# Kernel optimization log

Measured on AMD Instinct MI355X. Metric: run time of the kernel, lower is better.

The kernel has to match this reference:

```python
"""One inference step of a hybrid flow-matching backbone: interleaved 2-D neighbourhood attention
(layers 0, 2) and Conformer convolution module (layers 1, 3), each followed by a squared-ReLU MLP,
adaLN (shift/scale/gate) conditioning on every sub-layer, and context handled as an un-noised
prefix of the same trunk (same weights, modulated by the learned vector c_ctx).

Inputs:
  x_prompt (BATCH, SEQ, D_MODEL)            context tokens of new requests (group i)
  x_sample (DEC_BATCH, DEC_SEQ, D_MODEL)    noisy latent tokens on a flattened GRID_W-wide grid (group ii)
  cache_k, cache_v (DEC_BATCH, N_ATTN, PAST_LEN, N_HEADS, HEAD_DIM)
                                            cached context keys / values of the attention layers
  c (DEC_BATCH, D_MODEL)                    conditioning vectors of group ii
  c_ctx (D_MODEL,)                          learned conditioning vector of context tokens
  followed by the weights.
Output tuple:
  (y_prompt    (BATCH, SEQ, D_MODEL),
   y_sample    (DEC_BATCH, DEC_SEQ, D_MODEL),
   new_cache_k (BATCH, N_ATTN, SEQ, N_HEADS, HEAD_DIM),
   new_cache_v (BATCH, N_ATTN, SEQ, N_HEADS, HEAD_DIM))
"""
import jax, jax.numpy as jnp
from jax import lax
import numpy as np

D_MODEL = 1024
BATCH = 32
SEQ = 256
DEPTH = 4
DEC_BATCH = 4
DEC_SEQ = 1024
PAST_LEN = 256

GRID_W = 64
N_HEADS = 16
HEAD_DIM = D_MODEL // N_HEADS
WIN_ROWS_MAX = 8
WIN_COLS = 16
Q_COL_BLOCK = WIN_COLS
K_COL_BLOCK = 2 * WIN_COLS
CONV_WIDTH = 31
D_FF = 4 * D_MODEL
N_MIXERS = 2
N_ATTN = (DEPTH + 1) // 2
N_CONV = DEPTH // 2
RMS_EPS = 1e-6
LN_EPS = 1e-5


def rms_norm(x, g):
    xf = x.astype(jnp.float32)
    y = xf * lax.rsqrt(jnp.mean(xf * xf, axis=-1, keepdims=True) + RMS_EPS)
    return (y * g.astype(jnp.float32)).astype(x.dtype)


def layer_norm(x, g, b):
    xf = x.astype(jnp.float32)
    mu = jnp.mean(xf, axis=-1, keepdims=True)
    xc = xf - mu
    y = xc * lax.rsqrt(jnp.mean(xc * xc, axis=-1, keepdims=True) + LN_EPS)
    return (y * g.astype(jnp.float32) + b.astype(jnp.float32)).astype(x.dtype)


def adaln(cond, w, b):
    m = jax.nn.silu(cond) @ w + b
    return jnp.split(m, 6, axis=-1)


def modulate(h, shift, scale):
    return h * (1 + scale) + shift


def split_heads(x):
    return x.reshape(x.shape[0], x.shape[1], N_HEADS, HEAD_DIM)


def _na_indices(rows):
    """Static gather indices for the clamped 2-D neighbourhood (kr x WIN_COLS window)."""
    kr = min(WIN_ROWS_MAX, rows)
    r = np.arange(rows)
    row_start = np.clip(r - kr // 2, 0, rows - kr)
    row_idx = row_start[:, None] + np.arange(kr)[None, :]
    n_cb = GRID_W // Q_COL_BLOCK
    cb = np.arange(n_cb)
    kcol_start = np.clip(cb * Q_COL_BLOCK - WIN_COLS // 2, 0, GRID_W - K_COL_BLOCK)
    col_idx = kcol_start[:, None] + np.arange(K_COL_BLOCK)[None, :]
    qcol = cb[:, None] * Q_COL_BLOCK + np.arange(Q_COL_BLOCK)[None, :]
    win_start = np.clip(qcol - WIN_COLS // 2, 0, GRID_W - WIN_COLS)
    kc = col_idx[:, None, :]
    col_valid = (kc >= win_start[..., None]) & (kc < win_start[..., None] + WIN_COLS)
    mask = np.broadcast_to(col_valid[:, :, None, :], (n_cb, Q_COL_BLOCK, kr, K_COL_BLOCK))
    mask = mask.reshape(n_cb, Q_COL_BLOCK, kr * K_COL_BLOCK)
    d_row = row_idx - r[:, None] + (WIN_ROWS_MAX - 1)
    d_col = np.clip(kc - qcol[..., None] + (WIN_COLS - 1), 0, 2 * WIN_COLS - 2)
    return kr, n_cb, row_idx, col_idx, mask, d_row, d_col


def na_context(h, w_qkv, w_o):
    q, k, v = jnp.split(h @ w_qkv, 3, axis=-1)
    q, k, v = split_heads(q), split_heads(k), split_heads(v)
    s = jnp.einsum('bqhd,bkhd->bhqk', q, k).astype(jnp.float32) * (HEAD_DIM ** -0.5)
    p = jax.nn.softmax(s, axis=-1).astype(v.dtype)
    o = jnp.einsum('bhqk,bkhd->bqhd', p, v).reshape(h.shape[0], h.shape[1], D_MODEL)
    return o @ w_o, k, v


def na_latent(h, k_ctx, v_ctx, w_qkv, w_o, rpb):
    b, t = h.shape[0], h.shape[1]
    rows = t // GRID_W
    kr, n_cb, row_idx, col_idx, mask, d_row, d_col = _na_indices(rows)
    q, k, v = jnp.split(h @ w_qkv, 3, axis=-1)
    qg = q.reshape(b, rows, n_cb, Q_COL_BLOCK, N_HEADS, HEAD_DIM)
    kg = k.reshape(b, rows, GRID_W, N_HEADS, HEAD_DIM)
    vg = v.reshape(b, rows, GRID_W, N_HEADS, HEAD_DIM)
    ri = row_idx[:, None, :, None]
    ci = col_idx[None, :, None, :]
    n_loc = kr * K_COL_BLOCK
    kb = kg[:, ri, ci].reshape(b, rows, n_cb, n_loc, N_HEADS, HEAD_DIM)
    vb = vg[:, ri, ci].reshape(b, rows, n_cb, n_loc, N_HEADS, HEAD_DIM)
    rel = rpb[:, d_row[:, None, None, :, None], d_col[None, :, :, None, :]]
    rel = rel.reshape(N_HEADS, rows, n_cb, Q_COL_BLOCK, n_loc).astype(jnp.float32)
    bias = jnp.where(mask, rel, -jnp.inf)
    scale = HEAD_DIM ** -0.5
    s_loc = jnp.einsum('brjqhd,brjkhd->bhrjqk', qg, kb).astype(jnp.float32) * scale + bias[None]
    s_ctx = jnp.einsum('brjqhd,blhd->bhrjql', qg, k_ctx).astype(jnp.float32) * scale
    p = jax.nn.softmax(jnp.concatenate([s_loc, s_ctx], axis=-1), axis=-1).astype(v.dtype)
    o = (jnp.einsum('bhrjqk,brjkhd->brjqhd', p[..., :n_loc], vb)
         + jnp.einsum('bhrjql,blhd->brjqhd', p[..., n_loc:], v_ctx))
    return o.reshape(b, t, D_MODEL) @ w_o


def conv_module(h, w_pw1, w_dw, b_dw, ln_g, ln_b, w_pw2):
    a, g = jnp.split(h @ w_pw1, 2, axis=-1)
    u = a * jax.nn.sigmoid(g)
    u = lax.conv_general_dilated(
        u, w_dw[:, None, :].astype(u.dtype), window_strides=(1,),
        padding=[(CONV_WIDTH // 2, CONV_WIDTH // 2)],
        dimension_numbers=('NWC', 'WIO', 'NWC'), feature_group_count=D_MODEL) + b_dw
    u = jax.nn.silu(layer_norm(u, ln_g, ln_b))
    return u @ w_pw2


def sq_relu_mlp(h, w_up, w_down):
    return jnp.square(jax.nn.relu(h @ w_up)) @ w_down


def setup_inputs(seed: int = 0) -> dict:
    key = jax.random.key(seed)
    ks = jax.random.split(key, 21)
    d = D_MODEL

    def nrm(k, shape, s):
        return jax.random.normal(k, shape, jnp.float32) * s

    return {
        "x_prompt": nrm(ks[0], (BATCH, SEQ, d), 1.0),
        "x_sample": nrm(ks[1], (DEC_BATCH, DEC_SEQ, d), 1.0),
        "cache_k": nrm(ks[2], (DEC_BATCH, N_ATTN, PAST_LEN, N_HEADS, HEAD_DIM), 1.0),
        "cache_v": nrm(ks[3], (DEC_BATCH, N_ATTN, PAST_LEN, N_HEADS, HEAD_DIM), 1.0),
        "c": nrm(ks[4], (DEC_BATCH, d), 1.0),
        "c_ctx": nrm(ks[5], (d,), 1.0),
        "norm_g": 1.0 + nrm(ks[6], (DEPTH, 2, d), 0.02),
        "w_ada": nrm(ks[7], (DEPTH, d, 6 * d), 0.5 * d ** -0.5),
        "b_ada": nrm(ks[8], (DEPTH, 6 * d), 0.01),
        "w_qkv": nrm(ks[9], (N_ATTN, d, 3 * d), d ** -0.5),
        "w_o": nrm(ks[10], (N_ATTN, d, d), d ** -0.5),
        "rpb": nrm(ks[11], (N_ATTN, N_HEADS, 2 * WIN_ROWS_MAX - 1, 2 * WIN_COLS - 1), 0.1),
        "w_pw1": nrm(ks[12], (N_CONV, d, 2 * d), d ** -0.5),
        "w_dw": nrm(ks[13], (N_CONV, CONV_WIDTH, d), CONV_WIDTH ** -0.5),
        "b_dw": nrm(ks[14], (N_CONV, d), 0.01),
        "conv_ln_g": 1.0 + nrm(ks[15], (N_CONV, d), 0.02),
        "conv_ln_b": nrm(ks[16], (N_CONV, d), 0.01),
        "w_pw2": nrm(ks[17], (N_CONV, d, d), d ** -0.5),
        "w_up": nrm(ks[18], (DEPTH, d, D_FF), d ** -0.5),
        "w_down": nrm(ks[19], (DEPTH, D_FF, d), D_FF ** -0.5),
        "final_g": 1.0 + nrm(ks[20], (d,), 0.02),
    }


def reference(x_prompt, x_sample, cache_k, cache_v, c, c_ctx, norm_g, w_ada, b_ada,
              w_qkv, w_o, rpb, w_pw1, w_dw, b_dw, conv_ln_g, conv_ln_b, w_pw2,
              w_up, w_down, final_g):
    xp, xs = x_prompt, x_sample
    new_k, new_v = [], []
    for l in range(DEPTH):
        i = l // N_MIXERS
        sh1c, sc1c, g1c, sh2c, sc2c, g2c = adaln(c_ctx, w_ada[l], b_ada[l])
        sh1, sc1, g1, sh2, sc2, g2 = [m[:, None, :] for m in adaln(c, w_ada[l], b_ada[l])]
        hp = modulate(rms_norm(xp, norm_g[l, 0]), sh1c, sc1c)
        hs = modulate(rms_norm(xs, norm_g[l, 0]), sh1, sc1)
        if l % N_MIXERS == 0:
            yp, kp, vp = na_context(hp, w_qkv[i], w_o[i])
            new_k.append(kp)
            new_v.append(vp)
            ys = na_latent(hs, cache_k[:, i], cache_v[:, i], w_qkv[i], w_o[i], rpb[i])
        else:
            yp = conv_module(hp, w_pw1[i], w_dw[i], b_dw[i], conv_ln_g[i], conv_ln_b[i], w_pw2[i])
            ys = conv_module(hs, w_pw1[i], w_dw[i], b_dw[i], conv_ln_g[i], conv_ln_b[i], w_pw2[i])
        xp = xp + g1c * yp
        xs = xs + g1 * ys
        hp = modulate(rms_norm(xp, norm_g[l, 1]), sh2c, sc2c)
        hs = modulate(rms_norm(xs, norm_g[l, 1]), sh2, sc2)
        xp = xp + g2c * sq_relu_mlp(hp, w_up[l], w_down[l])
        xs = xs + g2 * sq_relu_mlp(hs, w_up[l], w_down[l])
    y_prompt = rms_norm(xp, final_g)
    y_sample = rms_norm(xs, final_g)
    new_cache_k = jnp.stack(new_k, axis=1)
    new_cache_v = jnp.stack(new_v, axis=1)
    return (y_prompt, y_sample, new_cache_k, new_cache_v)
```

## Files before the change

kernel.hip:

```cpp
#define SINGLE_LAUNCH 1
#define UP256 1
#include <hip/hip_runtime.h>
#include <hip/hip_cooperative_groups.h>
#include <cstdio>
#include <cstdint>
#include <cmath>
#include <utility>
namespace cg = cooperative_groups;
namespace pg8 {
#define PG8_LAS __attribute__((address_space(3)))
typedef unsigned short bf16_t;
typedef short bf16x8 __attribute__((ext_vector_type(8)));
typedef float f32x4 __attribute__((ext_vector_type(4)));
typedef unsigned u32x4 __attribute__((ext_vector_type(4)));
constexpr int RM = 192;
constexpr int BM = 256, BK = 64, HALF = 128, HTB = HALF * BK * 2  , STAGE_BYTES = 8 * HTB, NXCD = 8, WGM = 8;

__host__ __device__ __forceinline__ int lds_byte(int r, int c) { const int st = (r >> 4) * 2 + (c >> 5), rr = r & 15, cc = c & 31, ob = rr * 64 + cc * 2; return st * 1024 + (ob ^ (((ob >> 9) & 1) << 5)); }
__host__ __device__ __forceinline__ void stage_rc(int b, int& R, int& C) { const int st = b / 1024, sb = b % 1024, swz = sb ^ (((sb >> 9) & 1) << 5); R = (st >> 1) * 16 + swz / 64; C = (st & 1) * 32 + (swz % 64) / 2; }
__host__ __device__ __forceinline__ int perm32(int rho) { const int n = rho >> 4, i = rho & 15; return 8 * (i >> 2) + 4 * n + (i & 3); }

struct Unit { int pm, pn; };
struct Gemm { const bf16_t* A; const bf16_t* Bt; int M, N, K; };

// ... 516 lines not shown
    { f32x4* z = (f32x4*)(ws + WS_SS); const int NT = G * NTHR; float zf = 0.f; asm volatile("" : "+v"(zf));
      const f32x4 zz = (f32x4){zf, zf, zf, zf}; for (int v = bid * NTHR + tid; v < 9 * M / 4; v += NT) z[v] = zz; }
    __syncthreads();
    { LAS float* sil = (LAS float*)lds; LAS float* red = (LAS float*)(lds + 20480); float* mod = (float*)(ws + WS_MOD);
      for (int k = tid; k < 5 * 1024; k += NTHR) { const int cc = k >> 10, kk = k & 1023; const float v = cc == 0 ? P.c_ctx[kk] : P.c[(cc - 1) * 1024 + kk]; sil[k] = v / (1.f + __expf(-v)); }
      __syncthreads();
      const int kg = tid >> 4, cl = tid & 15; const bool cact = cl < 12;
      for (int item = bid; item < 512; item += G) { const int l = item >> 7, n0 = (item & 127) * 48;
          const float* W = P.w_ada + (size_t)l * D * 6144 + n0 + 4 * cl;
          f32x4 a[5];
#pragma unroll
          for (int cc = 0; cc < 5; ++cc) a[cc] = (f32x4){0.f, 0.f, 0.f, 0.f};
#pragma unroll 4
          for (int kk = 0; kk < 32; ++kk) { const int k = kg * 32 + kk; f32x4 w = (f32x4){0.f, 0.f, 0.f, 0.f}; if (cact) w = __builtin_nontemporal_load((const f32x4*)(W + (size_t)k * 6144));
#pragma unroll
              for (int cc = 0; cc < 5; ++cc) a[cc] += sil[cc * 1024 + k] * w; }
#pragma unroll
          for (int cc = 0; cc < 5; ++cc) *(LAS f32x4*)(red + (kg * 5 + cc) * 64 + 4 * cl) = a[cc];
          __syncthreads();
          if (tid < 320 && (tid & 63) < 48) { const int cc = tid >> 6, n = tid & 63; float s = 0.f;
#pragma unroll 8
              for (int g = 0; g < 32; ++g) s += red[(g * 5 + cc) * 64 + n];
              mod[(size_t)(l * 5 + cc) * 6144 + n0 + n] = s + P.b_ada[l * 6144 + n0 + n]; }
          __syncthreads();
      } }
}

__device__ __forceinline__ void norm_phase(const float* xp, const float* xs, bf16* H, float* yout, const float* g, const float* shift, const float* scale, int gw, int NGW, int lane) {
    f32x4 gv[4];
#pragma unroll
    for (int j = 0; j < 4; ++j) gv[j] = *(const f32x4*)(g + 4 * (lane + 64 * j));
    for (int m = gw; m < M; m += NGW) {
        const float* xrow = m < MP ? xp + (size_t)m * D : xs + (size_t)(m - MP) * D;
        const int cond = m < MP ? 0 : 1 + ((m - MP) >> 10);
        f32x4 v[4]; float ss = 0.f;
#pragma unroll
        for (int j = 0; j < 4; ++j) { v[j] = *(const f32x4*)(xrow + 4 * (lane + 64 * j)); ss += (v[j][0] * v[j][0] + v[j][1] * v[j][1]) + (v[j][2] * v[j][2] + v[j][3] * v[j][3]); }
        const float r = 1.0f / sqrtf(wave_sum(ss, lane) * (1.f / D) + 1e-6f);
        if (yout) {
#pragma unroll
            for (int j = 0; j < 4; ++j) *(f32x4*)(yout + (size_t)m * D + 4 * (lane + 64 * j)) = v[j] * r * gv[j];
        } else {
#pragma unroll
            for (int j = 0; j < 4; ++j) { const f32x4 sc = *(const f32x4*)(scale + cond * 6144 + 4 * (lane + 64 * j)), sh = *(const f32x4*)(shift + cond * 6144 + 4 * (lane + 64 * j));
                const f32x4 h = (v[j] * r * gv[j]) * (1.f + sc) + sh; u32x2 o; o.x = pk2(h[0], h[1]); o.y = pk2(h[2], h[3]);
                *(u32x2*)(H + (size_t)m * D + 4 * (lane + 64 * j)) = o; }
        }
    }
}

template <class F, int... I> __device__ __forceinline__ void sfor_impl(F&& f, std::integer_sequence<int, I...>) { (f(std::integral_constant<int, I>{}), ...); }
template <int N, class F> __device__ __forceinline__ void sfor(F&& f) { sfor_impl(f, std::make_integer_sequence<int, N>{}); }
__device__ __forceinline__ float dpp_add(float v, int ctrl_b1, int ctrl_4e, int dummy) { return v; }
__device__ __forceinline__ float wave_sum_dpp(float v) {
    v += __builtin_bit_cast(float, __builtin_amdgcn_update_dpp(0, __builtin_bit_cast(int, v), 0xB1, 0xf, 0xf, false));
    v += __builtin_bit_cast(float, __builtin_amdgcn_update_dpp(0, __builtin_bit_cast(int, v), 0x4E, 0xf, 0xf, false));
    v += __builtin_bit_cast(float, __builtin_amdgcn_update_dpp(0, __builtin_bit_cast(int, v), 0x141, 0xf, 0xf, false));
    v += __builtin_bit_cast(float, __builtin_amdgcn_update_dpp(0, __builtin_bit_cast(int, v), 0x140, 0xf, 0xf, false));
    const int vi = __builtin_bit_cast(int, v);
    return (__builtin_bit_cast(float, __builtin_amdgcn_readlane(vi, 0)) + __builtin_bit_cast(float, __builtin_amdgcn_readlane(vi, 16))) +
           (__builtin_bit_cast(float, __builtin_amdgcn_readlane(vi, 32)) + __builtin_bit_cast(float, __builtin_amdgcn_readlane(vi, 48)));
}
constexpr int CT = 16, CROWS = CT + 30, CCS = 16, CCH = (CROWS + CCS - 1) / CCS;
__device__ __forceinline__ void conv_phase(const bf16* U, bf16* Vc, const float* wdw, const float* bdw, const float* lng, const float* lnb, LAS unsigned char* lds, int tid, int lane, int wave, int G, int bid) {
    f32x2 w[31];
    sfor<31>([&](auto K) __attribute__((always_inline)) { constexpr int k = decltype(K)::value; w[k] = *(const f32x2*)(wdw + k * D + 2 * tid); });
    const f32x2 bd = *(const f32x2*)(bdw + 2 * tid), lg = *(const f32x2*)(lng + 2 * tid), lb = *(const f32x2*)(lnb + 2 * tid);
    LAS f32x2* part = (LAS f32x2*)lds;
    LAS f32x2* stats = part + 8 * CT;
    for (int unit = bid; unit < M / CT; unit += G) {
        const int m0 = unit * CT, seg = m0 < MP ? 0 : MP, L = m0 < MP ? 256 : 1024, t0 = (m0 - seg) & (L - 1);
        const bf16* Ub = U + (size_t)(m0 - t0) * D + 2 * tid;
        f32x2 acc[CT];
        sfor<CT>([&](auto O) __attribute__((always_inline)) { acc[decltype(O)::value] = bd; });
        sfor<CCH>([&](auto C) __attribute__((always_inline)) { constexpr int c = decltype(C)::value;
            unsigned raw[CCS];
            sfor<CCS>([&](auto I) __attribute__((always_inline)) { constexpr int i = decltype(I)::value, j = c * CCS + i;
                if constexpr (j < CROWS) { const int t = t0 - 15 + j, tc = min(max(t, 0), L - 1);
                    raw[i] = *(const unsigned*)(Ub + (size_t)tc * D); } });
            SB0();
            sfor<CCS>([&](auto I) __attribute__((always_inline)) { constexpr int i = decltype(I)::value, j = c * CCS + i;
                if constexpr (j < CROWS) { const int t = t0 - 15 + j; const unsigned rm = raw[i] & (unsigned)(-(int)((t >= 0) & (t < L))); const f32x2 u = (f32x2){bflo(rm), bfhi(rm)};
                    sfor<31>([&](auto K) __attribute__((always_inline)) { constexpr int k = decltype(K)::value, o = j - k;
                        if constexpr (o >= 0 && o < CT) acc[o] += u * w[k]; }); } });
        });
        sfor<CT>([&](auto O) __attribute__((always_inline)) { constexpr int o = decltype(O)::value;
            const float s = wave_sum_dpp(acc[o].x + acc[o].y), q = wave_sum_dpp(acc[o].x * acc[o].x + acc[o].y * acc[o].y); if (lane == 0) part[wave * CT + o] = (f32x2){s, q}; });
        __syncthreads();
        if (tid < CT) { float s = 0.f, q = 0.f;
#pragma unroll
            for (int wv = 0; wv < 8; ++wv) { const f32x2 p = part[wv * CT + tid]; s += p.x; q += p.y; }
            const float mean = s * (1.f / D), var = fmaxf(q * (1.f / D) - mean * mean, 0.f); stats[tid] = (f32x2){mean, 1.0f / sqrtf(var + 1e-5f)}; }
        __syncthreads();
        sfor<CT>([&](auto O) __attribute__((always_inline)) { constexpr int o = decltype(O)::value;
            const f32x2 st = stats[o]; f32x2 y = (acc[o] - st.x) * st.y * lg + lb;
            y.x = y.x * __builtin_amdgcn_rcpf(1.f + __expf(-y.x)); y.y = y.y * __builtin_amdgcn_rcpf(1.f + __expf(-y.y));
            *(unsigned*)(Vc + (size_t)(m0 + o) * D + 2 * tid) = pk2(y.x, y.y); });
        __syncthreads();
    }
}

__device__ __forceinline__ void final_norm_phase(const bf16* X, float* yout, const float* g, int gw, int NGW, int lane) {
    f32x4 gv[4];
#pragma unroll
    for (int j = 0; j < 4; ++j) gv[j] = *(const f32x4*)(g + 4 * (lane + 64 * j));
    for (int m = gw; m < M; m += NGW) {
        const bf16* xr = X + (size_t)m * D;
        f32x4 v[4]; float sq = 0.f;
#pragma unroll
        for (int j = 0; j < 4; ++j) { const u32x2 w = *(const u32x2*)(xr + 4 * (lane + 64 * j)); v[j] = (f32x4){bflo(w.x), bfhi(w.x), bflo(w.y), bfhi(w.y)};
            sq += (v[j][0] * v[j][0] + v[j][1] * v[j][1]) + (v[j][2] * v[j][2] + v[j][3] * v[j][3]); }
        const float r = 1.0f / sqrtf(wave_sum_dpp(sq) * (1.f / D) + 1e-6f);
#pragma unroll
        for (int j = 0; j < 4; ++j) __builtin_nontemporal_store(v[j] * r * gv[j], (f32x4*)(yout + (size_t)m * D + 4 * (lane + 64 * j)));
    }
}

__device__ __forceinline__ void prep_phase(const float* xp, const float* xs, bf16* H, float* ss0, const float* g, const float* scale, const float* mod, const bf16* Wt, float* shw, int gw, int NGW, int lane) {
    { f32x4 gv[4];
#pragma unroll
      for (int j = 0; j < 4; ++j) gv[j] = *(const f32x4*)(g + 4 * (lane + 64 * j));
      for (int m = gw; m < M; m += NGW) {
          const float* xrow = m < MP ? xp + (size_t)m * D : xs + (size_t)(m - MP) * D;
          const int cond = m < MP ? 0 : 1 + ((m - MP) >> 10);
          f32x4 v[4]; float sq = 0.f;
#pragma unroll
          for (int j = 0; j < 4; ++j) { v[j] = *(const f32x4*)(xrow + 4 * (lane + 64 * j)); sq += (v[j][0] * v[j][0] + v[j][1] * v[j][1]) + (v[j][2] * v[j][2] + v[j][3] * v[j][3]); }
          sq = wave_sum_dpp(sq); if (lane == 0) ss0[m] = sq;
          f32x4 sc[4];
#pragma unroll
          for (int j = 0; j < 4; ++j) sc[j] = *(const f32x4*)(scale + cond * 6144 + 4 * (lane + 64 * j));
#pragma unroll
          for (int j = 0; j < 4; ++j) { const f32x4 h = v[j] * gv[j] * (1.f + sc[j]); u32x2 o; o.x = pk2(h[0], h[1]); o.y = pk2(h[2], h[3]);
              *(u32x2*)(H + (size_t)m * D + 4 * (lane + 64 * j)) = o; }
      } }
    for (int it = gw; it < 4 * 8192; it += NGW) {
        const int l = it >> 13, which = (it >> 12) & 1, n = it & 4095, i = l >> 1; const bool conv = (l & 1) != 0;
        const int N = which ? 4096 : (conv ? 2048 : 3072);
        if (n >= N) continue;
        const bf16* wrow = Wt + (which ? W_UP + (size_t)l * 4 * MEL : (conv ? W_PW1 + (size_t)i * 2 * MEL : W_QKV + (size_t)i * 3 * MEL)) + (size_t)n * D;
        float wv[16];
#pragma unroll
        for (int jj = 0; jj < 4; ++jj) { const u32x2 w = *(const u32x2*)(wrow + 4 * (lane + 64 * jj)); wv[4 * jj] = bflo(w.x); wv[4 * jj + 1] = bfhi(w.x); wv[4 * jj + 2] = bflo(w.y); wv[4 * jj + 3] = bfhi(w.y); }
#pragma unroll
        for (int cond = 0; cond < 5; ++cond) { const float* sh = mod + (size_t)(l * 5 + cond) * 6144 + (which ? 3 : 0) * 1024; float dot = 0.f;
#pragma unroll
            for (int jj = 0; jj < 4; ++jj) { const f32x4 s4 = *(const f32x4*)(sh + 4 * (lane + 64 * jj)); dot += (s4[0] * wv[4 * jj] + s4[1] * wv[4 * jj + 1]) + (s4[2] * wv[4 * jj + 2] + s4[3] * wv[4 * jj + 3]); }
            dot = wave_sum_dpp(dot); if (lane == 0) shw[(size_t)((l * 2 + which) * 5 + cond) * 4096 + n] = dot; }
    }
}

constexpr float SCL = 0.125f * 1.4426950408889634f, LOG2E = 1.4426950408889634f;
__device__ __forceinline__ void vt_write(LAS bf16* Vt, int pitch, int slot, int chunk, u32x4 v) {
    LAS bf16* p = Vt + (8 * chunk) * pitch + slot;
    p[0] = (bf16)(v.x & 0xffffu); p[pitch] = (bf16)(v.x >> 16); p[2 * pitch] = (bf16)(v.y & 0xffffu); p[3 * pitch] = (bf16)(v.y >> 16);
    p[4 * pitch] = (bf16)(v.z & 0xffffu); p[5 * pitch] = (bf16)(v.z >> 16); p[6 * pitch] = (bf16)(v.w & 0xffffu); p[7 * pitch] = (bf16)(v.w >> 16);
}
template <int NB> __device__ __forceinline__ void softmax_part(f32x4 (&s)[NB], float& mx_out, float& sum_out, int lane, float m_floor = -INFINITY) {
    float mx = m_floor;
#pragma unroll
    for (int b = 0; b < NB; ++b) mx = fmaxf(mx, fmaxf(fmaxf(s[b][0], s[b][1]), fmaxf(s[b][2], s[b][3])));
    mx = fmaxf(mx, shx(mx, 16, lane)); mx = fmaxf(mx, shx(mx, 32, lane));
    float sum = 0.f;
#pragma unroll
    for (int b = 0; b < NB; ++b) {
#pragma unroll
        for (int e = 0; e < 4; ++e) { s[b][e] = __builtin_amdgcn_exp2f(s[b][e] - mx); sum += s[b][e]; } }
    sum += shx(sum, 16, lane); sum += shx(sum, 32, lane);
    mx_out = mx; sum_out = sum;
}
__device__ __forceinline__ bf16x8 pack_p(const f32x4& a, const f32x4& b) {
    u32x4 w; w.x = pk2(a[0], a[1]); w.y = pk2(a[2], a[3]); w.z = pk2(b[0], b[1]); w.w = pk2(b[2], b[3]); return __builtin_bit_cast(bf16x8, w);
}
__device__ __forceinline__ bf16x8 vt_read(const LAS bf16* p0, const LAS bf16* p1) {
    const s16x4 a = *(const LAS s16x4*)p0, b = *(const LAS s16x4*)p1; return (bf16x8){a[0], a[1], a[2], a[3], b[0], b[1], b[2], b[3]};
}
__device__ __forceinline__ f32x4 qk_block(const bf16* kp, const bf16x8& qf0, const bf16x8& qf1) {
    const bf16x8 k0 = *(const bf16x8*)kp, k1 = *(const bf16x8*)(kp + 32);
    f32x4 a = __builtin_amdgcn_mfma_f32_16x16x32_bf16(k0, qf0, (f32x4){0.f, 0.f, 0.f, 0.f}, 0, 0, 0);
    return __builtin_amdgcn_mfma_f32_16x16x32_bf16(k1, qf1, a, 0, 0, 0);
}
#define PV16(o, s, SLOT_EXPR, PITCH_) do { _Pragma("unroll") for (int pp = 0; pp < 8; ++pp) { const bf16x8 pf = pack_p(s[2 * pp], s[2 * pp + 1]); const int slot0 = (SLOT_EXPR); \
        _Pragma("unroll") for (int db = 0; db < 4; ++db) { const LAS bf16* vp = Vt + (16 * db + l15) * (PITCH_) + slot0; \
            o[db] = __builtin_amdgcn_mfma_f32_16x16x32_bf16(vt_read(vp, vp + 16), pf, o[db], 0, 0, 0); } } } while (0)

#ifndef CBN
#define CBN 4
#endif
__device__ __forceinline__ void attn_phase(const bf16* Qb, const bf16* Kb, const bf16* Vb, bf16* Ob, const bf16* CK, const bf16* CV, const float* rpb  ,
                                           int li, LAS unsigned char* lds, int tid, int lane, int wave, int G, int bid, int ulo, int uhi) {
    LAS bf16* Vt = (LAS bf16*)lds; LAS float* rpl = (LAS float*)(lds + 110592); LAS unsigned char* Kc = lds + LDS_KC;
    for (int u = bid + ulo; u < uhi; u += G) {
        int lz_ = lane; asm volatile("" : "+v"(lz_));
        const int l15 = lz_ & 15, g = lz_ >> 4;
        if (u < 512) {
            const int b = u >> 4, h = u & 15; constexpr int PITCH = 264;
            const int qrow0 = b * 256 + 32 * wave + l15;
            const bf16x8 qa0 = *(const bf16x8*)(Qb + (size_t)qrow0 * D + h * 64 + 8 * g), qa1 = *(const bf16x8*)(Qb + (size_t)qrow0 * D + h * 64 + 32 + 8 * g);
            const bf16x8 qb0 = *(const bf16x8*)(Qb + (size_t)(qrow0 + 16) * D + h * 64 + 8 * g), qb1 = *(const bf16x8*)(Qb + (size_t)(qrow0 + 16) * D + h * 64 + 32 + 8 * g);
            SB0();
            { int t2 = tid; asm volatile("" : "+v"(t2));
              const int key = t2 & 255, c0 = (t2 >> 8) * 4; const bf16* src = Vb + (size_t)(b * 256 + key) * D + h * 64 + 8 * c0; const bf16* ksrc = Kb + (size_t)(b * 256 + key) * D + h * 64 + 8 * c0;
              u32x4 v[4], kv[4];
#pragma unroll
              for (int c = 0; c < 4; ++c) { v[c] = *(const u32x4*)(src + 8 * c); kv[c] = *(const u32x4*)(ksrc + 8 * c); }
              SB0();
#pragma unroll
              for (int c = 0; c < 4; ++c) *(LAS u32x4*)(Kc + key * 144 + (c0 + c) * 16) = kv[c];
#pragma unroll
              for (int c = 0; c < 4; ++c) vt_write(Vt, PITCH, key, c0 + c, v[c]); }
            __syncthreads();
            SB0();
            f32x4 s0[16], s1[16];
            { const LAS unsigned char* kl = Kc + l15 * 144 + g * 16;
              sfor<16>([&](auto I) __attribute__((always_inline)) { constexpr int kb = decltype(I)::value;
                const bf16x8 k0 = *(const LAS bf16x8*)(kl + kb * (16 * 144)), k1 = *(const LAS bf16x8*)(kl + kb * (16 * 144) + 64);
                f32x4 a = __builtin_amdgcn_mfma_f32_16x16x32_bf16(k0, qa0, (f32x4){0.f, 0.f, 0.f, 0.f}, 0, 0, 0); s0[kb] = __builtin_amdgcn_mfma_f32_16x16x32_bf16(k1, qa1, a, 0, 0, 0) * SCL;
                f32x4 c = __builtin_amdgcn_mfma_f32_16x16x32_bf16(k0, qb0, (f32x4){0.f, 0.f, 0.f, 0.f}, 0, 0, 0); s1[kb] = __builtin_amdgcn_mfma_f32_16x16x32_bf16(k1, qb1, c, 0, 0, 0) * SCL; }); }
            { float mx, sum; softmax_part<16>(s0, mx, sum, lane);
              f32x4 o[4];
#pragma unroll
              for (int db = 0; db < 4; ++db) o[db] = (f32x4){0.f, 0.f, 0.f, 0.f};
              PV16(o, s0, 32 * pp + 4 * g, PITCH);
              const float rl = 1.0f / sum;
#pragma unroll
              for (int db = 0; db < 4; ++db) { const f32x4 ov = o[db] * rl; u32x2 w; w.x = pk2(ov[0], ov[1]); w.y = pk2(ov[2], ov[3]);
                  *(u32x2*)(Ob + (size_t)qrow0 * D + h * 64 + 16 * db + 4 * g) = w; } }
            { float mx, sum; softmax_part<16>(s1, mx, sum, lane);
              f32x4 o[4];
#pragma unroll
              for (int db = 0; db < 4; ++db) o[db] = (f32x4){0.f, 0.f, 0.f, 0.f};
              PV16(o, s1, 32 * pp + 4 * g, PITCH);
              const float rl = 1.0f / sum;
#pragma unroll
              for (int db = 0; db < 4; ++db) { const f32x4 ov = o[db] * rl; u32x2 w; w.x = pk2(ov[0], ov[1]); w.y = pk2(ov[2], ov[3]);
                  *(u32x2*)(Ob + (size_t)(qrow0 + 16) * D + h * 64 + 16 * db + 4 * g) = w; } }
            __syncthreads();
        } else {
            const int ui = u - 512, xcd = ui & 7, idx = (ui >> 3) & 63, uu = (G == 256) ? ((xcd * 8 + (idx >> 3)) << 3) + (idx & 7) : ui;
            const int b = uu >> 7, h = (uu >> 3) & 15, rp = uu & 7, r0 = 2 * rp; constexpr int PITCH = 840;
            const int rs0 = min(max(r0 - 4, 0), 8);
            const size_t tokb = (size_t)MP + (size_t)b * 1024;
            const int r = r0 + (wave >> 2), j = wave & 3, rs = min(max(r - 4, 0), 8), rrel = rs - rs0, kcs = min(max(16 * j - 8, 0), 32);
            const int qcol = 16 * j + l15, wst = min(max(qcol - 8, 0), 48);
            const size_t qtok = tokb + r * 64 + qcol;
            const bf16* kloc = Kb + (tokb + rs * 64 + kcs + l15) * D + h * 64 + 8 * g;
            bf16x8 kf[16][2];
#define LOAD_KLOC(H) sfor<8>([&](auto I) __attribute__((always_inline)) { constexpr int lb = 8 * (H) + decltype(I)::value; const bf16* kp = kloc + (size_t)((lb >> 1) * 64 + 16 * (lb & 1)) * D; kf[lb][0] = *(const bf16x8*)kp; kf[lb][1] = *(const bf16x8*)(kp + 32); })
            LOAD_KLOC(0);
            const bf16x8 qf0 = *(const bf16x8*)(Qb + qtok * D + h * 64 + 8 * g), qf1 = *(const bf16x8*)(Qb + qtok * D + h * 64 + 32 + 8 * g);
            SB0();
            { int t2 = tid; asm volatile("" : "+v"(t2));
              const int slotA = t2, slotB = t2 + NTHR, slotBc = min(slotB, 831);
              const bf16* srcA = (slotA < 576) ? Vb + (tokb + min(rs0 + (slotA >> 6), 15) * 64 + (slotA & 63)) * D + h * 64 : CV + ((size_t)(b * 2 + li) * 256 + (slotA - 576)) * D + h * 64;
              const bf16* srcB = (slotBc < 576) ? Vb + (tokb + min(rs0 + (slotBc >> 6), 15) * 64 + (slotBc & 63)) * D + h * 64 : CV + ((size_t)(b * 2 + li) * 256 + (slotBc - 576)) * D + h * 64;
              const int key = t2 & 255, c0 = (t2 >> 8) * 4; const bf16* ksrc = CK + ((size_t)(b * 2 + li) * 256 + key) * D + h * 64 + 8 * c0;
              u32x4 va[8], vb[8], kv[4];
#pragma unroll
              for (int c = 0; c < 8; ++c) { va[c] = *(const u32x4*)(srcA + 8 * c); vb[c] = *(const u32x4*)(srcB + 8 * c); }
#pragma unroll
              for (int c = 0; c < 4; ++c) kv[c] = *(const u32x4*)(ksrc + 8 * c);
              const float rv = rpb[h * 465 + min(t2, 464)];
              SB0();
#pragma unroll
              for (int c = 0; c < 8; ++c) vt_write(Vt, PITCH, slotA, c, va[c]);
              if (slotB < 832) {
#pragma unroll
                  for (int c = 0; c < 8; ++c) vt_write(Vt, PITCH, slotB, c, vb[c]); }
#pragma unroll
              for (int c = 0; c < 4; ++c) *(LAS u32x4*)(Kc + key * 144 + (c0 + c) * 16) = kv[c];
              if (t2 < 465) rpl[t2] = rv; }
            SB0(); LOAD_KLOC(1); SB0();
            __syncthreads();
            SB0();
            f32x4 o1[4]; float m1, l1, m2, l2;
#pragma unroll
            for (int db = 0; db < 4; ++db) o1[db] = (f32x4){0.f, 0.f, 0.f, 0.f};
            {
                int dcv[8]; unsigned vmask = 0u;
#pragma unroll
                for (int ce = 0; ce < 8; ++ce) { const int kc = kcs + 16 * (ce >> 2) + 4 * g + (ce & 3); vmask |= ((kc >= wst) && (kc < wst + 16)) ? (1u << ce) : 0u; dcv[ce] = min(max(kc - qcol + 15, 0), 30); }
                f32x4 s[16];
#define QK_LOC(H) sfor<8>([&](auto I) __attribute__((always_inline)) { constexpr int lb = 8 * (H) + decltype(I)::value, krow = lb >> 1, ch = lb & 1; \
                    f32x4 a = __builtin_amdgcn_mfma_f32_16x16x32_bf16(kf[lb][0], qf0, (f32x4){0.f, 0.f, 0.f, 0.f}, 0, 0, 0); a = __builtin_amdgcn_mfma_f32_16x16x32_bf16(kf[lb][1], qf1, a, 0, 0, 0); \
                    const LAS float* rp_row = rpl + (rs + krow - r + 7) * 31; float bias[4]; \
                    _Pragma("unroll") for (int e = 0; e < 4; ++e) bias[e] = rp_row[dcv[ch * 4 + e]]; \
                    _Pragma("unroll") for (int e = 0; e < 4; ++e) { const float t = a[e] * SCL + bias[e] * LOG2E; a[e] = ((vmask >> (ch * 4 + e)) & 1u) ? t : -INFINITY; } \
                    s[lb] = a; })
                QK_LOC(0); QK_LOC(1); SB0();
                softmax_part<16>(s, m1, l1, lane);
                PV16(o1, s, (rrel + pp) * 64 + kcs + 4 * g, PITCH);
            }
            SB0();
            {
                f32x4 s[16];
                { const LAS unsigned char* kl = Kc + l15 * 144 + g * 16;
                  sfor<16>([&](auto I) __attribute__((always_inline)) { constexpr int cb = decltype(I)::value;
                    const bf16x8 k0 = *(const LAS bf16x8*)(kl + cb * (16 * 144)), k1 = *(const LAS bf16x8*)(kl + cb * (16 * 144) + 64);
                    f32x4 a = __builtin_amdgcn_mfma_f32_16x16x32_bf16(k0, qf0, (f32x4){0.f, 0.f, 0.f, 0.f}, 0, 0, 0); s[cb] = __builtin_amdgcn_mfma_f32_16x16x32_bf16(k1, qf1, a, 0, 0, 0) * SCL; }); }
                softmax_part<16>(s, m2, l2, lane, m1);
                const float a1 = __builtin_amdgcn_exp2f(m1 - m2);
#pragma unroll
                for (int db = 0; db < 4; ++db) o1[db] = o1[db] * a1;
                l1 = l1 * a1 + l2;
                PV16(o1, s, 576 + 32 * pp + 4 * g, PITCH);
            }
            const float rl = 1.0f / l1;
            int r2_ = r; asm volatile("" : "+s"(r2_));
            const size_t qtok2 = tokb + r2_ * 64 + qcol;
#pragma unroll
            for (int db = 0; db < 4; ++db) { const f32x4 ov = o1[db] * rl; u32x2 w; w.x = pk2(ov[0], ov[1]); w.y = pk2(ov[2], ov[3]);
                *(u32x2*)(Ob + qtok2 * D + h * 64 + 16 * db + 4 * g) = w; }
            __syncthreads();
        }
    }
}

#define RLX_AGENT __ATOMIC_RELAXED, __HIP_MEMORY_SCOPE_AGENT
#define XB_TMO      128
#define XB_XCNT(j)  (256  + 64 * (j))
#define XB_XSUB(j)  (1280 + 64 * (j))
#define XB_XGEN(j)  (2304 + 64 * (j))
#define XB_TOP      3328
#define XB_TOPGEN   3392
#define XCD_BAR_WORDS 3456
#define XB_SPIN_CAP (1u << 18)

__device__ __forceinline__ unsigned xb_ld(unsigned* p)              { return __hip_atomic_load(p, __ATOMIC_RELAXED, __HIP_MEMORY_SCOPE_AGENT); }
__device__ __forceinline__ unsigned xb_add(unsigned* p, unsigned v) { return __hip_atomic_fetch_add(p, v, __ATOMIC_RELAXED, __HIP_MEMORY_SCOPE_AGENT); }
__device__ __forceinline__ unsigned xb_xcc_id() { return (unsigned)__builtin_amdgcn_s_getreg((3 << 11) | 20) & 0xFu; }
#define XB_SPIN(cond, bar) do { unsigned _sp = 0; while (cond) { __builtin_amdgcn_s_sleep(1); \
    if ((++_sp & 255u) == 0u) { if (xb_ld(&(bar)[XB_TMO])) break; if (_sp > XB_SPIN_CAP) { atomicAdd(&(bar)[XB_TMO], 1u); break; } } } } while (0)

struct XcdBarrier {
    unsigned* bar; unsigned x;
    volatile LAS unsigned* st;
};

__device__ __forceinline__ XcdBarrier xcd_barrier_post(unsigned* bar, volatile LAS unsigned* st) {
    XcdBarrier b; b.bar = bar; b.x = xb_xcc_id(); b.st = st;
    if (threadIdx.x == 0) (void)xb_add(&bar[XB_XCNT(b.x)], 1u);
    return b;
}
__device__ __forceinline__ void xcd_barrier_complete(unsigned* bar, unsigned x, unsigned& nloc, unsigned& nx) {
    const unsigned G = gridDim.x * gridDim.y * gridDim.z;
    unsigned sum, cnt, mine, sp = 0u;
    for (;;) {
        sum = 0u; cnt = 0u; mine = 0u;
#pragma unroll
        for (unsigned j = 0; j < 16; ++j) { const unsigned c = xb_ld(&bar[XB_XCNT(j)]); sum += c; cnt += (c > 0u) ? 1u : 0u; mine = (j == x) ? c : mine; }
        if (sum == G) break;
        __builtin_amdgcn_s_sleep(1);
        if ((++sp & 255u) == 0u) { if (xb_ld(&bar[XB_TMO])) break; if (sp > XB_SPIN_CAP) { atomicAdd(&bar[XB_TMO], 1u); break; } }
    }
    nloc = mine > 0u ? mine : 1u; nx = cnt > 0u ? cnt : 1u;
}

__device__ __forceinline__ void xcd_barrier(const XcdBarrier& b) {
    asm volatile("s_waitcnt vmcnt(0)" ::: "memory");
    __syncthreads();
    if (threadIdx.x == 0) {
        unsigned* bar = b.bar;
        __builtin_amdgcn_s_waitcnt(0);
        unsigned nloc = b.st[0], nx = b.st[1];
        if (nloc == 0u) { xcd_barrier_complete(bar, b.x, nloc, nx); b.st[0] = nloc; b.st[1] = nx; }
        const unsigned old = xb_add(&bar[XB_XSUB(b.x)], 1u);
        const unsigned gen = old / nloc;
        if (old + 1u == (gen + 1u) * nloc) {
            __builtin_amdgcn_fence(__ATOMIC_RELEASE, "agent");
            asm volatile("s_waitcnt vmcnt(0)" ::: "memory");
            const unsigned og = xb_add(&bar[XB_TOP], 1u);
            if (og + 1u == (gen + 1u) * nx) xb_add(&bar[XB_TOPGEN], 1u);
            else XB_SPIN(xb_ld(&bar[XB_TOPGEN]) == gen, bar);
            __builtin_amdgcn_fence(__ATOMIC_ACQUIRE, "agent");
            asm volatile("s_waitcnt vmcnt(0)" ::: "memory");
        } else {
            XB_SPIN(xb_ld(&bar[XB_TOPGEN]) == gen, bar);
            __builtin_amdgcn_fence(__ATOMIC_ACQUIRE, "agent");
            asm volatile("s_waitcnt vmcnt(0)" ::: "memory");
        }
    }
    __syncthreads();
}

constexpr int NPH = 2 + 5 * NL + 1;
struct Args { const float* in[21]; float* out; unsigned char* ws; int nprog, pad; int prog[48]; };
typedef const __attribute__((address_space(4))) Args* KArgPtr;
__global__ void __launch_bounds__(NTHR, 2) fwd_kernel(Args a_unused) {
    extern __shared__ __attribute__((aligned(16))) unsigned char lds_raw[];
    LAS unsigned char* lds = (LAS unsigned char*)lds_raw;
    cg::grid_group grid = cg::this_grid();
    const int wave0 = __builtin_amdgcn_readfirstlane((int)threadIdx.x >> 6);
    { volatile LAS unsigned* st0 = (volatile LAS unsigned*)(lds + LDS_ST); if (threadIdx.x < 2) st0[threadIdx.x] = 0u; }
    __syncthreads();
    XcdBarrier xbar; { KArgPtr kpb = (KArgPtr)__builtin_amdgcn_kernarg_segment_ptr(); xbar.bar = (unsigned*)kpb->ws; xbar.x = 0; xbar.st = (volatile LAS unsigned*)(lds + LDS_ST);
        if (blockIdx.x == 0) { for (int wI = threadIdx.x; wI < XCD_BAR_WORDS; wI += NTHR) __hip_atomic_store(xbar.bar + wI, 0u, __ATOMIC_RELAXED, __HIP_MEMORY_SCOPE_AGENT); } }
    int nprog; { KArgPtr kp0 = (KArgPtr)__builtin_amdgcn_kernarg_segment_ptr(); nprog = kp0->nprog; }
    for (int pc = 0; pc < nprog; ++pc) {
        KArgPtr kp = (KArgPtr)__builtin_amdgcn_kernarg_segment_ptr(); asm volatile("" : "+s"(kp));
        int z_ = 0; asm volatile("" : "+s"(z_));
        const int lane_ = (int)__builtin_amdgcn_mbcnt_hi(~0u, __builtin_amdgcn_mbcnt_lo(~0u, (unsigned)z_)); const int tid_ = wave0 * 64 + lane_;
        int bid_ = (int)__builtin_amdgcn_workgroup_id_x(), G_ = (int)gridDim.x; asm volatile("" : "+s"(bid_), "+s"(G_));
        const int pe_ = kp->prog[pc]; const int ph = pe_ & 63, amode = pe_ >> 6;
        const int tid = tid_, lane = lane_, wave = wave0, G = G_, bid = bid_;
        const int gw = bid * NWAVES + wave, NGW = G * NWAVES;
        Ptrs P; P = Ptrs{kp->in[0], kp->in[1], kp->in[2], kp->in[3], kp->in[4], kp->in[5], kp->in[6], kp->in[7], kp->in[8], kp->in[9], kp->in[10], kp->in[11], kp->in[12], kp->in[13], kp->in[14], kp->in[15], kp->in[16], kp->in[17], kp->in[18], kp->in[19], kp->in[20]};
        unsigned char* ws = kp->ws; float* outp = kp->out;
        float* mod = (float*)(ws + WS_MOD); bf16* Wt = (bf16*)(ws + WS_W); bf16* X = (bf16*)(ws + WS_X); bf16* H = (bf16*)(ws + WS_H);
        bf16* R = (bf16*)(ws + WS_R); bf16* Qb = R; bf16* Kb = R + (size_t)M * D; bf16* Vb = R + (size_t)2 * M * D; bf16* Ob = R + (size_t)3 * M * D;
        bf16* Ub = R; bf16* Vc = R + (size_t)M * D; bf16* Fb = R;
        const bf16* CK = (const bf16*)(ws + WS_CK); const bf16* CV = (const bf16*)(ws + WS_CV);
        float* out_y = outp; float* out_ck = outp + (size_t)M * D; float* out_cv = out_ck + (size_t)32 * 2 * 256 * 1024;
        float* SS = (float*)(ws + WS_SS); float* SHW = (float*)(ws + WS_SHW);
        if (ph == 0) { p0_phase(P, ws, lds, tid, lane, wave, G, bid); }
        else if (ph == 1) { prep_phase(P.x_prompt, P.x_sample, H, SS, P.norm_g, mod + 1 * 1024, mod, Wt, SHW, gw, NGW, lane); }
        else if (ph == NPH - 1) { final_norm_phase(X, out_y, P.final_g, gw, NGW, lane); }
        else if (ph >= 60) { }
        else {
            const int l = (ph - 2) / 5, s = (ph - 2) % 5, i = l >> 1; const bool conv = (l & 1) != 0;
            const float* modl = mod + (size_t)l * 5 * 6144;
            if (s == 0) {
                const float* ssl = SS + (size_t)(2 * l) * M; const float* shl = SHW + (size_t)((2 * l) * 5) * 4096;
                if (!conv) { pg8::Gemm gm{H, Wt + W_QKV + (size_t)i * 3 * MEL, M, 3 * D, D}; pg8::StaticOrder S; S.init(M, 3 * D, G, bid);
// ... 76 lines not shown
```

Measured before the change: 1.556 ms.

## XOR-swizzle transposed V tile in LDS and coalesce K/V staging loads

Adds an XOR swizzle on the slot index of the transposed V tile in LDS, on both the scalar writes and the MFMA reads, to cut LDS bank conflicts. It also remaps the K/V staging loops so consecutive threads fetch consecutive 16-byte chunks of the same token row, giving coalesced global loads in place of each thread reading a full row strip. The risk is that the swizzle must stay consistent between every writer and reader of Vt, and the 13-iteration staging loop with 8-byte-granularity index math adds address arithmetic and register pressure.

```diff
diff --git a/kernel.hip b/kernel.hip
--- a/kernel.hip
+++ b/kernel.hip
@@ -692,7 +692,7 @@
 
 constexpr float SCL = 0.125f * 1.4426950408889634f, LOG2E = 1.4426950408889634f;
 __device__ __forceinline__ void vt_write(LAS bf16* Vt, int pitch, int slot, int chunk, u32x4 v) {
-    LAS bf16* p = Vt + (8 * chunk) * pitch + slot;
+    LAS bf16* p = Vt + (8 * chunk) * pitch + (slot ^ (chunk << 2));
     p[0] = (bf16)(v.x & 0xffffu); p[pitch] = (bf16)(v.x >> 16); p[2 * pitch] = (bf16)(v.y & 0xffffu); p[3 * pitch] = (bf16)(v.y >> 16);
     p[4 * pitch] = (bf16)(v.z & 0xffffu); p[5 * pitch] = (bf16)(v.z >> 16); p[6 * pitch] = (bf16)(v.w & 0xffffu); p[7 * pitch] = (bf16)(v.w >> 16);
 }
@@ -721,8 +721,8 @@
     return __builtin_amdgcn_mfma_f32_16x16x32_bf16(k1, qf1, a, 0, 0, 0);
 }
 #define PV16(o, s, SLOT_EXPR, PITCH_) do { _Pragma("unroll") for (int pp = 0; pp < 8; ++pp) { const bf16x8 pf = pack_p(s[2 * pp], s[2 * pp + 1]); const int slot0 = (SLOT_EXPR); \
-        _Pragma("unroll") for (int db = 0; db < 4; ++db) { const LAS bf16* vp = Vt + (16 * db + l15) * (PITCH_) + slot0; \
-            o[db] = __builtin_amdgcn_mfma_f32_16x16x32_bf16(vt_read(vp, vp + 16), pf, o[db], 0, 0, 0); } } } while (0)
+        _Pragma("unroll") for (int db = 0; db < 4; ++db) { const LAS bf16* vr = Vt + (16 * db + l15) * (PITCH_); const int sw_ = (2 * db + (l15 >> 3)) << 2; \
+            o[db] = __builtin_amdgcn_mfma_f32_16x16x32_bf16(vt_read(vr + (slot0 ^ sw_), vr + ((slot0 + 16) ^ sw_)), pf, o[db], 0, 0, 0); } } } while (0)
 
 #ifndef CBN
 #define CBN 4
@@ -740,15 +740,15 @@
             const bf16x8 qb0 = *(const bf16x8*)(Qb + (size_t)(qrow0 + 16) * D + h * 64 + 8 * g), qb1 = *(const bf16x8*)(Qb + (size_t)(qrow0 + 16) * D + h * 64 + 32 + 8 * g);
             SB0();
             { int t2 = tid; asm volatile("" : "+v"(t2));
-              const int key = t2 & 255, c0 = (t2 >> 8) * 4; const bf16* src = Vb + (size_t)(b * 256 + key) * D + h * 64 + 8 * c0; const bf16* ksrc = Kb + (size_t)(b * 256 + key) * D + h * 64 + 8 * c0;
               u32x4 v[4], kv[4];
 #pragma unroll
-              for (int c = 0; c < 4; ++c) { v[c] = *(const u32x4*)(src + 8 * c); kv[c] = *(const u32x4*)(ksrc + 8 * c); }
+              for (int it = 0; it < 4; ++it) { const int idx = t2 + NTHR * it, key = idx >> 3, chunk = idx & 7; const size_t off = (size_t)(b * 256 + key) * D + h * 64 + 8 * chunk;
+                  v[it] = *(const u32x4*)(Vb + off); kv[it] = *(const u32x4*)(Kb + off); }
               SB0();
 #pragma unroll
-              for (int c = 0; c < 4; ++c) *(LAS u32x4*)(Kc + key * 144 + (c0 + c) * 16) = kv[c];
-#pragma unroll
-              for (int c = 0; c < 4; ++c) vt_write(Vt, PITCH, key, c0 + c, v[c]); }
+              for (int it = 0; it < 4; ++it) { const int idx = t2 + NTHR * it, key = idx >> 3, chunk = idx & 7;
+                  *(LAS u32x4*)(Kc + key * 144 + chunk * 16) = kv[it];
+                  vt_write(Vt, PITCH, key, chunk, v[it]); } }
             __syncthreads();
             SB0();
             f32x4 s0[16], s1[16];
@@ -791,24 +791,20 @@
             const bf16x8 qf0 = *(const bf16x8*)(Qb + qtok * D + h * 64 + 8 * g), qf1 = *(const bf16x8*)(Qb + qtok * D + h * 64 + 32 + 8 * g);
             SB0();
             { int t2 = tid; asm volatile("" : "+v"(t2));
-              const int slotA = t2, slotB = t2 + NTHR, slotBc = min(slotB, 831);
-              const bf16* srcA = (slotA < 576) ? Vb + (tokb + min(rs0 + (slotA >> 6), 15) * 64 + (slotA & 63)) * D + h * 64 : CV + ((size_t)(b * 2 + li) * 256 + (slotA - 576)) * D + h * 64;
-              const bf16* srcB = (slotBc < 576) ? Vb + (tokb + min(rs0 + (slotBc >> 6), 15) * 64 + (slotBc & 63)) * D + h * 64 : CV + ((size_t)(b * 2 + li) * 256 + (slotBc - 576)) * D + h * 64;
-              const int key = t2 & 255, c0 = (t2 >> 8) * 4; const bf16* ksrc = CK + ((size_t)(b * 2 + li) * 256 + key) * D + h * 64 + 8 * c0;
-              u32x4 va[8], vb[8], kv[4];
-#pragma unroll
-              for (int c = 0; c < 8; ++c) { va[c] = *(const u32x4*)(srcA + 8 * c); vb[c] = *(const u32x4*)(srcB + 8 * c); }
-#pragma unroll
-              for (int c = 0; c < 4; ++c) kv[c] = *(const u32x4*)(ksrc + 8 * c);
+              u32x4 vv[13], kv[4];
+#pragma unroll
+              for (int it = 0; it < 13; ++it) { const int idx = t2 + NTHR * it, slot = idx >> 3, chunk = idx & 7;
+                  const bf16* src = (slot < 576) ? Vb + (tokb + min(rs0 + (slot >> 6), 15) * 64 + (slot & 63)) * D + h * 64 : CV + ((size_t)(b * 2 + li) * 256 + (slot - 576)) * D + h * 64;
+                  vv[it] = *(const u32x4*)(src + 8 * chunk); }
+#pragma unroll
+              for (int it = 0; it < 4; ++it) { const int idx = t2 + NTHR * it, key = idx >> 3, chunk = idx & 7;
+                  kv[it] = *(const u32x4*)(CK + ((size_t)(b * 2 + li) * 256 + key) * D + h * 64 + 8 * chunk); }
               const float rv = rpb[h * 465 + min(t2, 464)];
               SB0();
 #pragma unroll
-              for (int c = 0; c < 8; ++c) vt_write(Vt, PITCH, slotA, c, va[c]);
-              if (slotB < 832) {
-#pragma unroll
-                  for (int c = 0; c < 8; ++c) vt_write(Vt, PITCH, slotB, c, vb[c]); }
-#pragma unroll
-              for (int c = 0; c < 4; ++c) *(LAS u32x4*)(Kc + key * 144 + (c0 + c) * 16) = kv[c];
+              for (int it = 0; it < 13; ++it) { const int idx = t2 + NTHR * it; vt_write(Vt, PITCH, idx >> 3, idx & 7, vv[it]); }
+#pragma unroll
+              for (int it = 0; it < 4; ++it) { const int idx = t2 + NTHR * it; *(LAS u32x4*)(Kc + (idx >> 3) * 144 + (idx & 7) * 16) = kv[it]; }
               if (t2 < 465) rpl[t2] = rv; }
             SB0(); LOAD_KLOC(1); SB0();
             __syncthreads();
```

After: 1.545 ms. Within noise of the previous version (-0.7%).
